# Optimization experiments

Measured on AMD Instinct MI355X. Metric: run time of the kernel, lower is better.

Reference implementation:

```python
import math
import jax, jax.numpy as jnp
from jax import lax

D_MODEL = 2048
BATCH = 2
SEQ = 4096
DEPTH = 2

GRID_W = 64
CTX_LEN = 256
N_MIXERS = 2
N_MLA_LAYERS = (DEPTH + N_MIXERS - 1) // N_MIXERS
N_HYENA_LAYERS = DEPTH // N_MIXERS
NORM_EPS = 1e-6
MLA_HEADS = 16
MLA_Q_RANK = 512
MLA_KV_RANK = 256
MLA_NOPE_DIM = 128
MLA_ROPE_DIM = 64
MLA_V_DIM = 128
MLA_IN_DIM = MLA_Q_RANK + MLA_KV_RANK + MLA_ROPE_DIM
ROPE_THETA = 10000.0
Q_BLOCK = 128
HYENA_ORDER = 2
HYENA_SHORT = 3
HYENA_BANDS = 16
HYENA_EMB = 1 + 2 * HYENA_BANDS
HYENA_FILTER_WIDTH = 64
HYENA_TARGET = 1e-2
HYENA_FAST_PCT = 0.3
HYENA_SLOW_PCT = 1.5
N_EXPERTS = 16
EC_CAPACITY_FACTOR = 2
EXPERT_FF = 1024


F32 = jnp.float32


def rmsnorm(x, g):
    x32 = x.astype(F32)
    y = x32 * lax.rsqrt(jnp.mean(x32 * x32, axis=-1, keepdims=True) + NORM_EPS)
    return (y * g.astype(F32)).astype(x.dtype)


def ada_modulation(cvec, w, b):
    m = jax.nn.silu(cvec) @ w + b
    return m.reshape(cvec.shape[0], 6, D_MODEL)


def modulate(h, shift, scale):
    return h * (1 + scale[:, None, :]) + shift[:, None, :]


def axial_rope_tables(rows):
    row = jnp.broadcast_to(jnp.arange(rows)[:, None], (rows, GRID_W)).reshape(-1).astype(F32)
    col = jnp.broadcast_to(jnp.arange(GRID_W)[None, :], (rows, GRID_W)).reshape(-1).astype(F32)
    n_freq = MLA_ROPE_DIM // 4
    inv = ROPE_THETA ** (-jnp.arange(n_freq, dtype=F32) / n_freq)
    ang = jnp.concatenate([row[:, None] * inv, col[:, None] * inv], axis=-1)
    return jnp.cos(ang), jnp.sin(ang)


def apply_rope(x, cos, sin):
    half = MLA_ROPE_DIM // 2
    x32 = x.astype(F32)
    x1, x2 = x32[..., :half], x32[..., half:]
    out = jnp.concatenate([x1 * cos - x2 * sin, x2 * cos + x1 * sin], axis=-1)
    return out.astype(x.dtype)


def mla_latents(h, w_in, g_q, g_kv, w_uq, w_ukv, with_queries):
    B, L, _ = h.shape
    if with_queries:
        proj = h @ w_in
        cq, rest = proj[..., :MLA_Q_RANK], proj[..., MLA_Q_RANK:]
    else:
        rest = h @ w_in[:, MLA_Q_RANK:]
    ckv, k_rope = rest[..., :MLA_KV_RANK], rest[..., MLA_KV_RANK:]
    kv = (rmsnorm(ckv, g_kv) @ w_ukv).reshape(B, L, MLA_HEADS, MLA_NOPE_DIM + MLA_V_DIM)
    k_nope, v = kv[..., :MLA_NOPE_DIM], kv[..., MLA_NOPE_DIM:]
    if with_queries:
        q = (rmsnorm(cq, g_q) @ w_uq).reshape(B, L, MLA_HEADS, MLA_NOPE_DIM + MLA_ROPE_DIM)
        return k_nope, k_rope, v, q[..., :MLA_NOPE_DIM], q[..., MLA_NOPE_DIM:]
    return k_nope, k_rope, v


def block_attention(q_nope, q_rope, k_nope, k_rope, v):
    B, L = q_nope.shape[:2]
    nb = L // Q_BLOCK
    scale = (MLA_NOPE_DIM + MLA_ROPE_DIM) ** -0.5

    def split(t):
        return jnp.moveaxis(t.reshape((B, nb, Q_BLOCK) + t.shape[2:]), 1, 0)

    def one_block(args):
        qn, qr = args
        s = jnp.einsum('bqhd,bkhd->bhqk', qn, k_nope) + jnp.einsum('bqhr,bkr->bhqk', qr, k_rope)
        p = jax.nn.softmax(s.astype(F32) * scale, axis=-1).astype(v.dtype)
        return jnp.einsum('bhqk,bkhd->bqhd', p, v)

    o = lax.map(one_block, (split(q_nope), split(q_rope)))
    return jnp.moveaxis(o, 0, 1).reshape(B, L, MLA_HEADS * MLA_V_DIM)


def mla_mixer(h, h_c, rows, ctx_out, w_in, g_q, g_kv, w_uq, w_ukv, w_o):
    cos, sin = axial_rope_tables(rows)
    kn, kr, v, qn, qr = mla_latents(h, w_in, g_q, g_kv, w_uq, w_ukv, True)
    qr = apply_rope(qr, cos[:, None, :], sin[:, None, :])
    kr = apply_rope(kr, cos, sin)
    ctx_side = mla_latents(h_c, w_in, g_q, g_kv, w_uq, w_ukv, ctx_out)
    kn_c, kr_c, v_c = ctx_side[0], ctx_side[1], ctx_side[2]
    o = block_attention(qn, qr,
                        jnp.concatenate([kn, kn_c], axis=1),
                        jnp.concatenate([kr, kr_c], axis=1),
                        jnp.concatenate([v, v_c], axis=1))
    y = o @ w_o
    y_c = None
    if ctx_out:
        y_c = block_attention(ctx_side[3], ctx_side[4], kn_c, kr_c, v_c) @ w_o
    return y, y_c


def hyena_filters(L, w1, b1, w2, b2, w3, b3, freq):
    t = jnp.arange(L, dtype=F32) / L
    w = 2 * math.pi * jnp.arange(L, dtype=F32) / L
    bands = jnp.linspace(1e-4, HYENA_BANDS - 1, HYENA_BANDS, dtype=F32)
    ang = w[:, None] * bands[None, :]
    z = jnp.concatenate([t[:, None], jnp.cos(ang), -jnp.sin(ang)], axis=-1)
    fr = freq.astype(F32)
    a = jnp.sin(fr * (z @ w1.astype(F32) + b1.astype(F32)))
    a = jnp.sin(fr * (a @ w2.astype(F32) + b2.astype(F32)))
    hf = (a @ w3.astype(F32) + b3.astype(F32)).reshape(L, HYENA_ORDER, 2, D_MODEL)
    max_decay = math.log(HYENA_TARGET) / HYENA_FAST_PCT
    min_decay = math.log(HYENA_TARGET) / HYENA_SLOW_PCT
    deltas = jnp.linspace(min_decay, max_decay, D_MODEL, dtype=F32)
    hf = hf * jnp.exp(-t[:, None] * jnp.abs(deltas))[:, None, None, :]
    fwd = hf[:, :, 0]
    bwd = hf[1:, :, 1][::-1]
    k2 = jnp.concatenate([fwd, jnp.zeros((1, HYENA_ORDER, D_MODEL), F32), bwd], axis=0)
    k2 = k2 * lax.rsqrt(jnp.sum(k2 * k2, axis=0, keepdims=True) + NORM_EPS)
    return jnp.fft.rfft(k2, axis=0)


def short_conv(u, w, b):
    L = u.shape[1]
    up = jnp.pad(u, ((0, 0), (1, 1), (0, 0)))
    return up[:, :L] * w[0] + up[:, 1:L + 1] * w[1] + up[:, 2:] * w[2] + b


def long_conv(z, kf, skip):
    L = z.shape[1]
    z32 = z.astype(F32)
    zf = jnp.fft.rfft(z32, n=2 * L, axis=1)
    y = jnp.fft.irfft(zf * kf[None], n=2 * L, axis=1)[:, :L]
    return (y + skip.astype(F32) * z32).astype(z.dtype)


def hyena_mixer(h, w_in, conv_w, conv_b, f_w1, f_b1, f_w2, f_b2, f_w3, f_b3, f_freq, skip, w_out):
    L = h.shape[1]
    u = short_conv(h @ w_in, conv_w, conv_b)
    v, x1, x2 = u[..., :D_MODEL], u[..., D_MODEL:2 * D_MODEL], u[..., 2 * D_MODEL:]
    kf = hyena_filters(L, f_w1, f_b1, f_w2, f_b2, f_w3, f_b3, f_freq)
    z = x1 * long_conv(v, kf[:, 0], skip[0])
    z = x2 * long_conv(z, kf[:, 1], skip[1])
    return z @ w_out


def expert_choice_ffn(h, w_router, w_gate, w_up, w_down):
    B, T, D = h.shape
    cap = EC_CAPACITY_FACTOR * T // N_EXPERTS
    aff = jax.nn.softmax((h @ w_router).astype(F32), axis=-1)
    g, idx = lax.top_k(jnp.swapaxes(aff, 1, 2), cap)
    xg = jax.vmap(lambda hb, ib: hb[ib])(h, idx)
    a = jnp.einsum('becd,edf->becf', xg, w_gate)
    u = jnp.einsum('becd,edf->becf', xg, w_up)
    y = jnp.einsum('becf,efd->becd', jax.nn.silu(a) * u, w_down) * g[..., None].astype(h.dtype)
    return jax.vmap(lambda ib, yb: jnp.zeros((T, D), h.dtype).at[ib.reshape(-1)].add(yb.reshape(-1, D)))(idx, y)


def setup_inputs(seed: int = 0) -> dict:
    key = jax.random.key(seed)
    ks = jax.random.split(key, 32)
    D, E, F = D_MODEL, N_EXPERTS, EXPERT_FF
    nm, nh = N_MLA_LAYERS, N_HYENA_LAYERS

    def nrm(k, shape, scale):
        return jax.random.normal(k, shape, F32) * scale

    return {
        'x': nrm(ks[0], (BATCH, SEQ, D), 1.0),
        'c': nrm(ks[1], (BATCH, D), 1.0),
        'ctx': nrm(ks[2], (BATCH, CTX_LEN, D), 1.0),
        'c_ctx': nrm(ks[3], (D,), 1.0),
        'ada_w': nrm(ks[4], (DEPTH, D, 6 * D), 0.5 * D ** -0.5),
        'ada_b': nrm(ks[5], (DEPTH, 6 * D), 0.01),
        'norm_g': 1.0 + nrm(ks[6], (DEPTH, 2, D), 0.01),
        'final_g': 1.0 + nrm(ks[7], (D,), 0.01),
        'mla_w_in': nrm(ks[8], (nm, D, MLA_IN_DIM), D ** -0.5),
        'mla_g_q': 1.0 + nrm(ks[9], (nm, MLA_Q_RANK), 0.01),
        'mla_g_kv': 1.0 + nrm(ks[10], (nm, MLA_KV_RANK), 0.01),
        'mla_w_uq': nrm(ks[11], (nm, MLA_Q_RANK, MLA_HEADS * (MLA_NOPE_DIM + MLA_ROPE_DIM)), MLA_Q_RANK ** -0.5),
        'mla_w_ukv': nrm(ks[12], (nm, MLA_KV_RANK, MLA_HEADS * (MLA_NOPE_DIM + MLA_V_DIM)), MLA_KV_RANK ** -0.5),
        'mla_w_o': nrm(ks[13], (nm, MLA_HEADS * MLA_V_DIM, D), (MLA_HEADS * MLA_V_DIM) ** -0.5),
        'hy_w_in': nrm(ks[14], (nh, D, 3 * D), D ** -0.5),
        'hy_conv_w': nrm(ks[15], (nh, HYENA_SHORT, 3 * D), 0.6),
        'hy_conv_b': nrm(ks[16], (nh, 3 * D), 0.01),
        'hy_f_w1': nrm(ks[17], (nh, HYENA_EMB, HYENA_FILTER_WIDTH), HYENA_EMB ** -0.5),
        'hy_f_b1': nrm(ks[18], (nh, HYENA_FILTER_WIDTH), 0.1),
        'hy_f_w2': nrm(ks[19], (nh, HYENA_FILTER_WIDTH, HYENA_FILTER_WIDTH), HYENA_FILTER_WIDTH ** -0.5),
        'hy_f_b2': nrm(ks[20], (nh, HYENA_FILTER_WIDTH), 0.1),
        'hy_f_w3': nrm(ks[21], (nh, HYENA_FILTER_WIDTH, HYENA_ORDER * 2 * D), HYENA_FILTER_WIDTH ** -0.5),
        'hy_f_b3': nrm(ks[22], (nh, HYENA_ORDER * 2 * D), 0.01),
        'hy_f_freq': 1.0 + nrm(ks[23], (nh, HYENA_FILTER_WIDTH), 0.1),
        'hy_skip': nrm(ks[24], (nh, HYENA_ORDER, D), 0.5),
        'hy_w_out': nrm(ks[25], (nh, D, D), D ** -0.5),
        'moe_w_router': nrm(ks[26], (DEPTH, D, E), D ** -0.5),
        'moe_w_gate': nrm(ks[27], (DEPTH, E, D, F), D ** -0.5),
        'moe_w_up': nrm(ks[28], (DEPTH, E, D, F), D ** -0.5),
        'moe_w_down': nrm(ks[29], (DEPTH, E, F, D), F ** -0.5),
    }


def reference(x, c, ctx, c_ctx, ada_w, ada_b, norm_g, final_g,
              mla_w_in, mla_g_q, mla_g_kv, mla_w_uq, mla_w_ukv, mla_w_o,
              hy_w_in, hy_conv_w, hy_conv_b, hy_f_w1, hy_f_b1, hy_f_w2, hy_f_b2,
              hy_f_w3, hy_f_b3, hy_f_freq, hy_skip, hy_w_out,
              moe_w_router, moe_w_gate, moe_w_up, moe_w_down):
    ROWS = x.shape[1] // GRID_W
    for i in range(DEPTH):
        kind = i % N_MIXERS
        m = i // N_MIXERS
        ctx_out = any(j % N_MIXERS == 0 for j in range(i + 1, DEPTH))
        ctx_in = ctx_out or kind == 0
        mod = ada_modulation(c, ada_w[i], ada_b[i])
        h = modulate(rmsnorm(x, norm_g[i, 0]), mod[:, 0], mod[:, 1])
        h_c, mod_c = None, None
        if ctx_in:
            mod_c = ada_modulation(c_ctx[None], ada_w[i], ada_b[i])
            h_c = modulate(rmsnorm(ctx, norm_g[i, 0]), mod_c[:, 0], mod_c[:, 1])
        if kind == 0:
            y, y_c = mla_mixer(h, h_c, ROWS, ctx_out, mla_w_in[m], mla_g_q[m], mla_g_kv[m],
                               mla_w_uq[m], mla_w_ukv[m], mla_w_o[m])
        else:
            hp = (hy_w_in[m], hy_conv_w[m], hy_conv_b[m], hy_f_w1[m], hy_f_b1[m], hy_f_w2[m],
                  hy_f_b2[m], hy_f_w3[m], hy_f_b3[m], hy_f_freq[m], hy_skip[m], hy_w_out[m])
            y = hyena_mixer(h, *hp)
            y_c = hyena_mixer(h_c, *hp) if ctx_out else None
        x = x + mod[:, 2][:, None, :] * y
# ... rest of the reference not shown
```

## Files before the change

### kernel.hip

```cpp
#include <hip/hip_runtime.h>
#include <cstdio>
#include <cstdint>
namespace pg8 {
#define PG8_LAS __attribute__((address_space(3)))
typedef unsigned short bf16_t;
typedef short bf16x8 __attribute__((ext_vector_type(8)));
typedef float f32x4 __attribute__((ext_vector_type(4)));
typedef unsigned u32x4 __attribute__((ext_vector_type(4)));
constexpr int BM = 256, BK = 64, HALF = 128, HTB = HALF * BK * 2  , STAGE_BYTES = 8 * HTB, NXCD = 8, WGM = 8;

__host__ __device__ __forceinline__ int lds_byte(int r, int c) { const int st = (r >> 4) * 2 + (c >> 5), rr = r & 15, cc = c & 31, ob = rr * 64 + cc * 2; return st * 1024 + (ob ^ (((ob >> 9) & 1) << 5)); }
__host__ __device__ __forceinline__ void stage_rc(int b, int& R, int& C) { const int st = b / 1024, sb = b % 1024, swz = sb ^ (((sb >> 9) & 1) << 5); R = (st >> 1) * 16 + swz / 64; C = (st & 1) * 32 + (swz % 64) / 2; }
__host__ __device__ __forceinline__ int perm32(int rho) { const int n = rho >> 4, i = rho & 15; return 8 * (i >> 2) + 4 * n + (i & 3); }

struct Unit { int pm, pn; };
struct Gemm { const bf16_t* A; const bf16_t* Bt; int M, N, K; };

struct StaticOrder {
    int nM, nN, nwg, G, c;
    __host__ __device__ void init(int M, int N, int G_, int c_) { nM = M / BM; nN = N / BM; nwg = nM * nN; G = G_; c = c_; }
    __host__ __device__ bool next(int i, Unit& u) const {
        const long L = (long)i * G + c; if (L >= nwg) return false;
        int wgid = (int)L; { const int q = nwg / NXCD, r = nwg % NXCD, xcd = wgid % NXCD, off = wgid / NXCD; wgid = (xcd < r ? xcd * (q + 1) : r * (q + 1) + (xcd - r) * q) + off; }
        const int nig = WGM * nN, gid = wgid / nig, fm = gid * WGM, gsz = (nM - fm) < WGM ? (nM - fm) : WGM;
// ... 357 lines not shown
__device__ __forceinline__ const float* arg_in(int i) {
    const __attribute__((address_space(4))) unsigned long long* ka = (const __attribute__((address_space(4))) unsigned long long*)__builtin_amdgcn_kernarg_segment_ptr();
    asm volatile("" : "+s"(ka));
    return (const float*)(const __attribute__((address_space(1))) float*)ka[i];
}
#define WSP(T, off) ((T*)(F.ws + (off)))

__device__ __forceinline__ int uq_srccol(int n) { const int hh = n / 192, jj = n - hh * 192; if (jj < 128) return n; const int r = jj - 128; return hh * 192 + 128 + (r >> 1) + 32 * (r & 1); }
template <bool VEC>
__device__ __forceinline__ void transpose_item(const float* src, int N, int c0, int k0, bf16* dst, int K, LAS float* scr, int lane) {
    if constexpr (VEC) {
        const float* s = src + (size_t)k0 * N + c0 + (lane & 15) * 4;
        f32x4 v[16];
#pragma unroll
        for (int i = 0; i < 16; ++i) v[i] = __builtin_nontemporal_load((const f32x4*)(s + (size_t)(4 * i + (lane >> 4)) * N));
#pragma unroll
        for (int i = 0; i < 16; ++i) { LAS float* d = scr + (4 * i + (lane >> 4)) * 65 + (lane & 15) * 4; d[0] = v[i][0]; d[1] = v[i][1]; d[2] = v[i][2]; d[3] = v[i][3]; }
    } else {
        const int sc = uq_srccol(c0 + lane);
        const float* s = src + (size_t)k0 * N + sc;
#pragma unroll 16
        for (int kk = 0; kk < 64; ++kk) scr[kk * 65 + lane] = s[(size_t)kk * N];
    }
    LDS_WAIT(); asm volatile("" ::: "memory");
    const int c = lane & 7;
#pragma unroll
    for (int jj = 0; jj < 8; ++jj) { const int n = (lane >> 3) + 8 * jj; const LAS float* s = scr + (8 * c) * 65 + n;
        v4u o; o.x = pk2(s[0 * 65], s[1 * 65]); o.y = pk2(s[2 * 65], s[3 * 65]); o.z = pk2(s[4 * 65], s[5 * 65]); o.w = pk2(s[6 * 65], s[7 * 65]);
        *(v4u*)(dst + (size_t)n * K + k0 + 8 * c) = o; }
    LDS_WAIT(); asm volatile("" ::: "memory");
}
__device__ __forceinline__ float silu_f(float x) { return x / (1.0f + __expf(-x)); }

constexpr int CI0 = 32 * 13, CI1 = 8 * 48, CI2 = 4 * 64, CI3 = 32 * 32, CI4 = 32 * 32, CI5 = 32 * 96, CI_DENSE = CI0 + CI1 + CI2 + CI3 + CI4 + CI5, CI_GU = 16 * 1024, CI_D = 16 * 512;
__device__ __forceinline__ void convert_dense(Frame& F) {
    const int lane = opq(F.tid) & 63;
    const int gw = F.vcu * NWAVES + F.wave, NGW = F.G * NWAVES;
    LAS float* scr = (LAS float*)(F.lds + F.wave * 16640);
#pragma unroll 1
    for (int it = gw; it < CI_DENSE; it += NGW) {
        int r = it; const float* src; int N, c0, k0, K; bf16* dst; bool vec = true;
        if (r < CI0) { const int kb = r / 13, nb = r % 13; src = arg_in(8); N = INDIM; c0 = nb * 64; k0 = kb * 64; K = DM; dst = WSP(bf16, WS_WIN) + (size_t)nb * 64 * DM; }
        else if ((r -= CI0) < CI1) { const int kb = r / 48, nb = r % 48; src = arg_in(11); N = QW; c0 = nb * 64; k0 = kb * 64; K = QRANK; dst = WSP(bf16, WS_WUQ) + (size_t)nb * 64 * QRANK; vec = false; }
        else if ((r -= CI1) < CI2) { const int kb = r / 64, nb = r % 64; src = arg_in(12); N = KVW; c0 = nb * 64; k0 = kb * 64; K = KVRANK; dst = WSP(bf16, WS_WUKV) + (size_t)nb * 64 * KVRANK; }
        else if ((r -= CI2) < CI3) { const int kb = r / 32, nb = r % 32; src = arg_in(13); N = DM; c0 = nb * 64; k0 = kb * 64; K = DM; dst = WSP(bf16, WS_WO) + (size_t)nb * 64 * DM; }
        else if ((r -= CI3) < CI4) { const int kb = r / 32, nb = r % 32; src = arg_in(25); N = DM; c0 = nb * 64; k0 = kb * 64; K = DM; dst = WSP(bf16, WS_HYWOUT) + (size_t)nb * 64 * DM; }
        else { r -= CI4; const int kb = r / 96, nb = r % 96; src = arg_in(14); N = 3 * DM; c0 = nb * 64; k0 = kb * 64; K = DM; dst = WSP(bf16, WS_HYWIN) + (size_t)nb * 64 * DM; }
        if (vec) transpose_item<true>(src, N, c0, k0, dst, K, scr, lane); else transpose_item<false>(src, N, c0, k0, dst, K, scr, lane);
    }
}
__device__ __forceinline__ void convert_moe(Frame& F, int layer) {
    const int lane = opq(F.tid) & 63;
    const int gw = F.vcu * NWAVES + F.wave, NGW = F.G * NWAVES;
    LAS float* scr = (LAS float*)(F.lds + F.wave * 16640);
    __syncthreads();
    const float* wg = arg_in(27) + (size_t)layer * NE * DM * FFD; const float* wu = arg_in(28) + (size_t)layer * NE * DM * FFD; const float* wd = arg_in(29) + (size_t)layer * NE * FFD * DM;
    bf16* dgu = WSP(bf16, WS_WGU) + (size_t)layer * NE * 2048 * DM; bf16* dd = WSP(bf16, WS_WD) + (size_t)layer * NE * 2048 * FFD;
#pragma unroll 1
    for (int it = gw; it < CI_GU + CI_D; it += NGW) {
        int r = it; const float* src; int N, c0, k0, K; bf16* dst;
        if (r < CI_GU) { const int ex = r >> 10, q = r & 1023, kb = q >> 5, nb = q & 31;
            src = (((nb >> 1) & 1) ? wu : wg) + (size_t)ex * DM * FFD; N = FFD; c0 = (nb >> 2) * 128 + (nb & 1) * 64; k0 = kb * 64; K = DM; dst = dgu + ((size_t)ex * 2048 + nb * 64) * DM; }
        else { r -= CI_GU; const int ex = r >> 9, q = r & 511, kb = q >> 5, nb = q & 31;
            src = wd + (size_t)ex * FFD * DM; N = DM; c0 = nb * 64; k0 = kb * 64; K = FFD; dst = dd + ((size_t)ex * 2048 + nb * 64) * FFD; }
        transpose_item<true>(src, N, c0, k0, dst, K, scr, lane);
    }
    __syncthreads();
}
__device__ __forceinline__ void p0_prologue(Frame& F) {
    const int lane = opq(F.tid) & 63;
#ifndef NO_PA
    convert_dense(F);
#endif
    __syncthreads();
#ifndef NO_PB
    {
        LAS float* sv = (LAS float*)F.lds;
        LAS float* part = sv + 3 * DM;
        { const float* cin = arg_in(1); const float* cctx = arg_in(3);
        for (int i = F.tid; i < 3 * DM; i += 512) { const float cv = i < 2 * DM ? cin[i] : cctx[i - 2 * DM]; sv[i] = silu_f(cv); } }
        __syncthreads();
        float* mod = WSP(float, WS_MOD); const float* adaw = arg_in(4); const float* adab = arg_in(5);
        const int q = F.tid % 24, kg = F.tid / 24;
        for (int un = F.vcu; un < 256; un += F.G) {
            const int layer = un >> 7, n0 = (un & 127) * 96;
            const float* W = adaw + (size_t)layer * DM * 6 * DM + n0 + q * 4;
            f32x4 a0 = {0.f, 0.f, 0.f, 0.f}, a1 = a0, a2 = a0;
            if (kg < 21) {
#pragma unroll 8
                for (int k = kg; k < DM; k += 21) { const f32x4 w = *(const f32x4*)(W + (size_t)k * (6 * DM)); a0 += sv[k] * w; a1 += sv[DM + k] * w; a2 += sv[2 * DM + k] * w; }
                LAS float* pp = part + kg * 288 + q * 4;
                *(LAS f32x4*)pp = a0; *(LAS f32x4*)(pp + 96) = a1; *(LAS f32x4*)(pp + 192) = a2;
            }
            __syncthreads();
            if (F.tid < 288) { const int m = F.tid / 96, nn = F.tid % 96; float s = adab[(size_t)layer * 6 * DM + n0 + nn];
#pragma unroll
                for (int g = 0; g < 21; ++g) s += part[g * 288 + F.tid];
                mod[((size_t)layer * 3 + m) * 6 * DM + n0 + nn] = s; }
            __syncthreads();
        }
    }
#endif
    __syncthreads();
#ifndef NO_PC
    {
// ... 215 lines not shown
        }
    }
}
__device__ __forceinline__ void p15_transpose(Frame& F) {
    const int lane = opq(F.tid) & 63;
    const int gw = F.vcu * NWAVES + F.wave, NGW = F.G * NWAVES;
    const bf16* ZT = WSP(bf16, WS_ZT); bf16* Z = WSP(bf16, WS_Z);
    LAS bf16* scr = (LAS bf16*)(F.lds + F.wave * 8704);
    for (int tl = gw; tl < (DM / 64) * (MX / 64); tl += NGW) {
        const int dt = tl & 31, tt = tl >> 5;
#pragma unroll
        for (int i = 0; i < 8; ++i) { const int d = 8 * i + (lane >> 3); const v4u w = *(const v4u*)(ZT + (size_t)(dt * 64 + d) * MX + tt * 64 + (lane & 7) * 8);
            LAS bf16* p = scr + d * 68 + (lane & 7) * 8; *(LAS v2u*)p = (v2u){w.x, w.y}; *(LAS v2u*)(p + 4) = (v2u){w.z, w.w}; }
        LDS_WAIT(); asm volatile("" ::: "memory");
#pragma unroll
        for (int i = 0; i < 8; ++i) { const int tk = 8 * i + (lane >> 3), d0 = (lane & 7) * 8; unsigned short h[8];
#pragma unroll
            for (int q = 0; q < 8; ++q) h[q] = scr[(d0 + q) * 68 + tk];
            v4u o; o.x = h[0] | ((unsigned)h[1] << 16); o.y = h[2] | ((unsigned)h[3] << 16); o.z = h[4] | ((unsigned)h[5] << 16); o.w = h[6] | ((unsigned)h[7] << 16);
            *(v4u*)(Z + (size_t)(tt * 64 + tk) * DM + dt * 64 + d0) = o; }
        LDS_WAIT(); asm volatile("" ::: "memory");
    }
}

namespace att {
constexpr int NW = 8, QBLK = 32, KVBLK = 64, KROW = 384  ;
constexpr float SCALE = 0.07216878364870322f;
constexpr float THR = 8.f;
#ifndef ATT_SDEPTH
#define ATT_SDEPTH 1
#endif
constexpr int SDEPTH = ATT_SDEPTH;
constexpr int SHM_V = KVBLK * 128 * 2, SHM_K = KVBLK * KROW, SHM_QR = 2 * SHM_V + 2 * SHM_K + NW * 64 * 4  , SHM_ATTN = SHM_QR + NW * 4096;
#define KSWZ(row, colB) ((row) * 384 + ((colB) ^ (((row) & 7) << 4)))
#define SBAR() __builtin_amdgcn_sched_barrier(0)
__device__ __forceinline__ int crow(int r, int hi) { return (r & 3) + 8 * (r >> 2) + 4 * hi; }
__device__ __forceinline__ void partialSM(f32x16& p0, f32x16& p1, float& m_reg, float& mn, float& alpha) {
  constexpr float C = SCALE * 1.4426950408889634f;
  float pmax = p0[0];
#pragma unroll
  for (int r = 1; r < 16; ++r) pmax = fmaxf(pmax, p0[r]);
#pragma unroll
  for (int r = 0; r < 16; ++r) pmax = fmaxf(pmax, p1[r]);
  { auto rr = __builtin_amdgcn_permlane32_swap(__float_as_uint(pmax), __float_as_uint(pmax), false, false);
    pmax = fmaxf(__uint_as_float(rr[0]), __uint_as_float(rr[1])); }
  if (__builtin_expect(__all(pmax - m_reg <= THR / SCALE), 1)) { mn = m_reg; alpha = 1.f; }
  else { mn = fmaxf(m_reg, pmax); alpha = __builtin_amdgcn_exp2f((m_reg - mn) * C); m_reg = mn; }
  const float mnC = -mn * C;
#pragma unroll
  for (int r = 0; r < 16; ++r) p0[r] = fmaf(p0[r], C, mnC);
#pragma unroll
  for (int r = 0; r < 16; ++r) p1[r] = fmaf(p1[r], C, mnC);
#pragma unroll
  for (int r = 0; r < 16; ++r) p0[r] = __builtin_amdgcn_exp2f(p0[r]);
}
__device__ __forceinline__ void finishSM(f32x16& p0, f32x16& p1, float alpha, float& l_reg, bf16x8& pa0, bf16x8& pa1, bf16x8& pa2, bf16x8& pa3) {
#pragma unroll
  for (int r = 0; r < 16; ++r) p1[r] = __builtin_amdgcn_exp2f(p1[r]);
  float ps = 0;
#pragma unroll
  for (int r = 0; r < 16; ++r) ps += p0[r];
#pragma unroll
  for (int r = 0; r < 16; ++r) ps += p1[r];
  { auto rr = __builtin_amdgcn_permlane32_swap(__float_as_uint(ps), __float_as_uint(ps), false, false);
    ps = __uint_as_float(rr[0]) + __uint_as_float(rr[1]); }
  l_reg = l_reg * alpha + ps;
#define PK4(P, BASE, OUT) do { unsigned a0 = pk2(P[BASE + 0], P[BASE + 1]), a1 = pk2(P[BASE + 2], P[BASE + 3]);   \
// ... 20 lines not shown
  s16x4 r; asm volatile("ds_read_b64_tr_b16 %0, %1 offset:%2" : "=&v"(r) : "v"(vb), "i"(OFF) : "memory"); return r;
}
template <int D0> __device__ __forceinline__ void pv_one(f32x16& od, int vb, bf16x8 pa0, bf16x8 pa1, bf16x8 pa2, bf16x8 pa3) {
  const s16x4 l0 = tr_read<v_rd_off(D0, 0, 0)>(vb), h0 = tr_read<v_rd_off(D0, 0, 1)>(vb), l1 = tr_read<v_rd_off(D0, 1, 0)>(vb), h1 = tr_read<v_rd_off(D0, 1, 1)>(vb);
  const s16x4 l2 = tr_read<v_rd_off(D0, 2, 0)>(vb), h2 = tr_read<v_rd_off(D0, 2, 1)>(vb), l3 = tr_read<v_rd_off(D0, 3, 0)>(vb), h3 = tr_read<v_rd_off(D0, 3, 1)>(vb);
  asm volatile("s_waitcnt lgkmcnt(0)" ::: "memory"); SBAR();
#define PKV(L, H) (bf16x8){L[0], L[1], L[2], L[3], H[0], H[1], H[2], H[3]}
  od = __builtin_amdgcn_mfma_f32_32x32x16_bf16(pa0, PKV(l0, h0), od, 0, 0, 0);
  od = __builtin_amdgcn_mfma_f32_32x32x16_bf16(pa1, PKV(l1, h1), od, 0, 0, 0);
  od = __builtin_amdgcn_mfma_f32_32x32x16_bf16(pa2, PKV(l2, h2), od, 0, 0, 0);
  od = __builtin_amdgcn_mfma_f32_32x32x16_bf16(pa3, PKV(l3, h3), od, 0, 0, 0);
#undef PKV
}
__device__ __forceinline__ void pv_d0(f32x16* o, int vb, bf16x8 pa0, bf16x8 pa1, bf16x8 pa2, bf16x8 pa3) {
  pv_one<0>(o[0], vb, pa0, pa1, pa2, pa3); pv_one<1>(o[1], vb, pa0, pa1, pa2, pa3); pv_one<2>(o[2], vb, pa0, pa1, pa2, pa3); pv_one<3>(o[3], vb, pa0, pa1, pa2, pa3);
}
__device__ __forceinline__ void attn_body(const bf16* __restrict__ Qb, const bf16* __restrict__ Kn, const bf16* __restrict__ Kr, const bf16* __restrict__ Vh, bf16* __restrict__ Ob, int seq, char* lds) {
  constexpr int LDQ = 3072, LDK = 4096, LDR = 64, LDO = 2048;
  const int tid = threadIdx.x, wid = tid >> 6, lane = tid & 63, r32 = lane & 31, hi = lane >> 5;
  char* V_lds = lds; char* K_lds = lds + 2 * SHM_V;
  float* ws = (float*)(lds + 2 * SHM_V + 2 * SHM_K) + wid * 64; float* li_l = ws; float* al_l = ws + 32;
  float m_reg = -1e30f, l_reg = 0; f32x16 o[4] = {}; bf16x8 qr[8];
  char* qL = lds + SHM_QR + wid * 4096 + lane * 16;
  const bf16* Qw = Qb + (unsigned)((wid * QBLK + r32) * LDQ + hi * 8);
#pragma unroll
  for (int d0 = 0; d0 < 8; ++d0) qr[d0] = *reinterpret_cast<const bf16x8*>(Qw + d0 * 16);
#pragma unroll
  for (int d0 = 8; d0 < 12; ++d0) *reinterpret_cast<bf16x8*>(qL + (d0 - 8) * 1024) = *reinterpret_cast<const bf16x8*>(Qw + d0 * 16);
  const int sr = tid >> 4, sc = (tid & 15) * 8, vst0 = v_st(sr, sc), vst1 = v_st(32 + sr, sc);
  const int rr = tid >> 3, rc = (tid & 7) * 8;
  const unsigned o_s0 = (unsigned)(sr * LDK + sc), o_s1 = (unsigned)((32 + sr) * LDK + sc), o_r = (unsigned)(rr * LDR + rc);
  int kb[4];
#pragma unroll
  for (int q = 0; q < 4; ++q) kb[q] = r32 * 384 + ((q * 32 + hi * 16) ^ ((r32 & 7) << 4));
  const int vb0 = (int)(uintptr_t)V_lds + v_rd_base(lane);
  struct { bf16x8 vs0, vs1, ks0, ks1, kr0; } sr_[SDEPTH];
#define SLOAD(i, k0) do { const bf16* Vt = Vh + (size_t)(k0) * LDK; const bf16* Kt = Kn + (size_t)(k0) * LDK; const bf16* Rt = Kr + (size_t)(k0) * LDR; \
    sr_[i].vs0 = *(const bf16x8*)(Vt + o_s0); sr_[i].vs1 = *(const bf16x8*)(Vt + o_s1); sr_[i].ks0 = *(const bf16x8*)(Kt + o_s0); sr_[i].ks1 = *(const bf16x8*)(Kt + o_s1); \
    sr_[i].kr0 = *(const bf16x8*)(Rt + o_r); } while (0)
#define SWRITE(b, i) do { *(bf16x8*)(V_lds + (b) * SHM_V + vst0) = sr_[i].vs0; *(bf16x8*)(V_lds + (b) * SHM_V + vst1) = sr_[i].vs1; const int kc = sc * 2;               \
    *(bf16x8*)(K_lds + (b) * SHM_K + KSWZ(sr, kc)) = sr_[i].ks0; *(bf16x8*)(K_lds + (b) * SHM_K + KSWZ(32 + sr, kc)) = sr_[i].ks1;                       \
    *(bf16x8*)(K_lds + (b) * SHM_K + KSWZ(rr, 256 + rc * 2)) = sr_[i].kr0; } while (0)
#define SWAIT() do { if constexpr (SDEPTH == 2) asm volatile("s_waitcnt vmcnt(5)" ::: "memory"); else asm volatile("s_waitcnt vmcnt(0)" ::: "memory"); } while (0)
#define RESC(a) do { if (__any((a) < 1.f)) { if (hi == 0) al_l[r32] = (a); asm volatile("s_waitcnt lgkmcnt(0)" ::: "memory"); \
    _Pragma("unroll") for (int d = 0; d < 4; ++d) _Pragma("unroll") for (int r = 0; r < 16; ++r) o[d][r] *= al_l[crow(r, hi)]; } } while (0)
  f32x16 pA0, pA1, pB0, pB1; float mnA, mnB, alA, alB; bf16x8 pa0, pa1, pa2, pa3; const int NT = seq / KVBLK;
  constexpr int SE = 0, SO = SDEPTH - 1;
  SLOAD(SE, 0); asm volatile("s_waitcnt vmcnt(0)" ::: "memory"); SWRITE(0, SE); __syncthreads();
  qkt(pA0, pA1, K_lds, qr, qL, kb); partialSM(pA0, pA1, m_reg, mnA, alA);
  SLOAD(SO, KVBLK); if constexpr (SDEPTH == 2) { if (2 < NT) SLOAD(SE, 2 * KVBLK); }
  SWAIT(); SWRITE(1, SO); __syncthreads();
  for (int j = 1; j + 1 < NT; j += 2) {
    SBAR(); qkt(pB0, pB1, K_lds + SHM_K, qr, qL, kb);
    finishSM(pA0, pA1, alA, l_reg, pa0, pa1, pa2, pa3); SBAR();
    SLOAD(SO, (j + SDEPTH) * KVBLK); SBAR();
    pv_d0(o, vb0, pa0, pa1, pa2, pa3); partialSM(pB0, pB1, m_reg, mnB, alB);
    __syncthreads(); SWAIT(); SWRITE(0, SE);
    RESC(alB); __syncthreads();
    SBAR(); qkt(pA0, pA1, K_lds, qr, qL, kb);
    finishSM(pB0, pB1, alB, l_reg, pa0, pa1, pa2, pa3); SBAR();
    if (SDEPTH == 1 || j + 3 < NT) SLOAD(SE, (j + 1 + SDEPTH) * KVBLK); SBAR();
    pv_d0(o, vb0 + SHM_V, pa0, pa1, pa2, pa3); partialSM(pA0, pA1, m_reg, mnA, alA);
    __syncthreads(); SWAIT(); SWRITE(1, SO);
    RESC(alA); __syncthreads();
  }
  SBAR(); qkt(pB0, pB1, K_lds + SHM_K, qr, qL, kb);
  finishSM(pA0, pA1, alA, l_reg, pa0, pa1, pa2, pa3); SBAR();
  pv_d0(o, vb0, pa0, pa1, pa2, pa3); partialSM(pB0, pB1, m_reg, mnB, alB);
  __syncthreads(); RESC(alB);
  finishSM(pB0, pB1, alB, l_reg, pa0, pa1, pa2, pa3); SBAR();
  pv_d0(o, vb0 + SHM_V, pa0, pa1, pa2, pa3);
  if (hi == 0) li_l[r32] = l_reg; asm volatile("s_waitcnt lgkmcnt(0)" ::: "memory");
  float rli[16];
#pragma unroll
  for (int r = 0; r < 16; ++r) rli[r] = __builtin_amdgcn_rcpf(li_l[crow(r, hi)]);
  bf16* Ow = Ob + (size_t)(wid * QBLK) * LDO;
#pragma unroll
  for (int r = 0; r < 16; ++r) { const int orow = crow(r, hi);
#pragma unroll
    for (int d0 = 0; d0 < 4; ++d0) Ow[(unsigned)(orow * LDO + d0 * 32 + r32)] = (bf16)(pk2(o[d0][r] * rli[r], 0.f) & 0xffffu); }
#undef SLOAD
#undef SWRITE
#undef SWAIT
#undef RESC
}
}
__device__ __forceinline__ void p6_attention(Frame& F) {
    const bf16* Q = WSP(bf16, WS_Q); const bf16* KV = WSP(bf16, WS_KV); const bf16* KR = WSP(bf16, WS_KROPE); bf16* O = WSP(bf16, WS_O);
    const int nun = NB * NH * (SEQ / 256);
    for (int i = 0; ; ++i) {
        int bh, qb;
        if (F.G == 256) { if (i >= 2) break; const int x = blockIdx.x & 7, j = blockIdx.x >> 3; bh = (i * 8 + x) * 2 + (j >> 4); qb = j & 15; }
        else { const int L = i * F.G + (int)blockIdx.x; if (L >= nun) break; bh = L >> 4; qb = L & 15; }
        const int b = bh >> 4, h = bh & 15;
        __syncthreads();
        att::attn_body(Q + ((size_t)b * LT + qb * 256) * QW + h * 192, KV + (size_t)b * LT * KVW + h * 256, KR + (size_t)b * LT * 64, KV + (size_t)b * LT * KVW + h * 256 + 128,
                       O + ((size_t)b * SEQ + qb * 256) * DM + h * 128, LT, (char*)F.ldsg);
    }
    __syncthreads();
}

namespace hy {
typedef float cpx __attribute__((ext_vector_type(2)));
__device__ __forceinline__ cpx cmul(cpx a, cpx b) { return (cpx){a.x * b.x - a.y * b.y, a.x * b.y + a.y * b.x}; }
__device__ __forceinline__ cpx cmulc(cpx a, cpx b) { return (cpx){a.x * b.x + a.y * b.y, a.y * b.x - a.x * b.y}; }
__device__ __forceinline__ cpx cadd(cpx a, cpx b) { return a + b; }
__device__ __forceinline__ cpx csub(cpx a, cpx b) { return a - b; }
template <int S> __device__ __forceinline__ cpx mul_i(cpx a) { return S < 0 ? (cpx){a.y, -a.x} : (cpx){-a.y, a.x}; }
template <int S> __device__ __forceinline__ void dft4(cpx& x0, cpx& x1, cpx& x2, cpx& x3) {
    const cpx t0 = cadd(x0, x2), t1 = csub(x0, x2), t2 = cadd(x1, x3), t3 = mul_i<S>(csub(x1, x3));
    x0 = cadd(t0, t2); x2 = csub(t0, t2); x1 = cadd(t1, t3); x3 = csub(t1, t3);
}
template <int S> __device__ __forceinline__ cpx tw16(cpx a, int m) {
    constexpr float C1 = 0.9238795325112867f, S1 = 0.3826834323650898f, R = 0.7071067811865476f;
    cpx w;
    switch (m) { case 0: return a; case 1: w = (cpx){C1, -S1}; break; case 2: w = (cpx){R, -R}; break; case 3: w = (cpx){S1, -C1}; break; case 4: w = (cpx){0.f, -1.f}; break; case 6: w = (cpx){-R, -R}; break; default: w = (cpx){-C1, S1}; break; }
    if (S > 0) w.y = -w.y;
    return cmul(a, w);
}
template <int S> __device__ __forceinline__ void dft16(cpx (&v)[16]) {
#pragma unroll
    for (int a = 0; a < 4; ++a) { dft4<S>(v[a], v[a + 4], v[a + 8], v[a + 12]);
#pragma unroll
        for (int d = 1; d < 4; ++d) v[a + 4 * d] = tw16<S>(v[a + 4 * d], a * d); }
#pragma unroll
    for (int d = 0; d < 4; ++d) dft4<S>(v[4 * d], v[4 * d + 1], v[4 * d + 2], v[4 * d + 3]);
}
__device__ __forceinline__ constexpr int SL(int k) { return 4 * (k & 3) + (k >> 2); }
__device__ __forceinline__ int PI(int i) { return i + (i >> 4); }
typedef LAS cpx* lbuf;
typedef const LAS cpx* ltab;
__device__ __forceinline__ cpx tw_lookup(ltab T, int m) { return cmul(T[64 + (m >> 6)], T[m & 63]); }
// ... 125 lines not shown
        cpx vv[8];
        HY_CONV(0, rv, vv);
        const float sk0 = skip[d], sk1 = skip[DM + d];
        { HY_TW8();
#pragma unroll
        for (int i = 0; i < 8; ++i) { bufX[p0 + i] = vv[i]; bufX[4352 + p0 + i] = cmul(vv[i], tw8[i]); } }
        __syncthreads();
        conv_core<0>(bx, bw, A, ap, special, rs0, pw1, b2);
        Raw r2; HY_ISSUE(2, r2);
        { cpx x1c[8]; HY_CONV(1, r1, x1c); HY_TW8();
#pragma unroll
        for (int i = 0; i < 8; ++i) { const cpx ye = bufX[p0 + i], yo = bufX[4352 + p0 + i]; const cpx y = cadd(ye, cmulc(yo, tw8[i]));
            vv[i] = (cpx){x1c[i].x * (y.x + sk0 * vv[i].x), x1c[i].y * (y.y + sk0 * vv[i].y)};
            bufX[p0 + i] = vv[i]; bufX[4352 + p0 + i] = cmul(vv[i], tw8[i]); } }
        __syncthreads();
        conv_core<1>(bx, bw, A, ap, special, rs1, pw1, b2);
        cpx x2c[8]; HY_CONV(2, r2, x2c); HY_TW8();
        unsigned ob0[4], ob1[4];
#pragma unroll
        for (int i = 0; i < 8; i += 2) { float z0[2], z1[2];
#pragma unroll
            for (int q = 0; q < 2; ++q) { const cpx ye = bufX[p0 + i + q], yo = bufX[4352 + p0 + i + q]; const cpx y = cadd(ye, cmulc(yo, tw8[i + q]));
                z0[q] = x2c[i + q].x * (y.x + sk1 * vv[i + q].x); z1[q] = x2c[i + q].y * (y.y + sk1 * vv[i + q].y); }
            ob0[i >> 1] = pk2(z0[0], z0[1]); ob1[i >> 1] = pk2(z1[0], z1[1]); }
        *(v4u*)(ZT + (size_t)d * MX + n0) = (v4u){ob0[0], ob0[1], ob0[2], ob0[3]};
        *(v4u*)(ZT + (size_t)d * MX + SEQ + n0) = (v4u){ob1[0], ob1[1], ob1[2], ob1[3]};
    }
    __syncthreads();
#undef HY_ISSUE
#undef HY_CONV
#undef HY_TW8
}

#ifndef MK_SINGLE
#define MK_SINGLE 1
#endif
struct Args { const float* in[30]; float* out; unsigned char* ws; int ph_lo, ph_hi; };
__global__ void __launch_bounds__(NWAVES * 64, 2) mk_fwd(Args args) {
    extern __shared__ __attribute__((aligned(16))) unsigned char lds[];
    Frame F;
    F.lds = (LAS unsigned char*)lds; F.ldsg = lds;
    F.tid = threadIdx.x; F.wave = __builtin_amdgcn_readfirstlane(F.tid >> 6);
    F.G = gridDim.x; { const int bx = blockIdx.x; F.vcu = (F.G % 8 == 0) ? (bx % 8) * (F.G / 8) + bx / 8 : bx; }
    F.out = args.out; F.ws = args.ws;
    volatile LAS unsigned* MISC = (volatile LAS unsigned*)(F.lds + MISC_OFF);
    if (F.tid < 32) MISC[F.tid] = 0u;
    __syncthreads();
    unsigned* ctl = (unsigned*)(F.ws + WS_CTL);
    XcdBarrier bar; bar.bar = ctl + CW_BAR; bar.x = 0; bar.st = nullptr;
    if (MK_SINGLE) bar = xcd_barrier_post(ctl + CW_BAR, MISC + 8);
    const int lo = args.ph_lo, hi = args.ph_hi;
#ifndef PH_MASK
#define PH_MASK 0x1fffff
#endif
#ifndef PROBE_DUP
#define PROBE_DUP 0
#endif
#define IN(k) (((PH_MASK >> (k)) & 1) && lo <= (k) && (k) < hi)
#define REP(k) for (int rep_ = 0; rep_ < (((PROBE_DUP >> (k)) & 1) ? 2 : 1); ++rep_)
#ifndef PROBE_XBAR
#define PROBE_XBAR 0
#endif
#define SEAM(k) do { if (MK_SINGLE && IN(k) && IN((k) + 1)) { xcd_barrier(bar); if (PROBE_XBAR) xcd_barrier(bar); } } while (0)
    using namespace pg8;
    const bf16_t* Hb = WSP(bf16_t, WS_H);
    float* mod = WSP(float, WS_MOD);

    if (IN(0)) REP(0) { p0_prologue(F); convert_moe(F, 0); convert_moe(F, 1); } SEAM(0);
    if (IN(1)) REP(1) { p1_norm0(F); } SEAM(1);
    if (IN(2)) REP(2) {
        Gemm g{Hb, WSP(bf16_t, WS_WIN), MT, INPAD, DM}; StaticOrder S; S.init(MT, INPAD, F.G, (int)blockIdx.x);
        EpiF32Plain E{WSP(float, WS_PROJ), INPAD, 0x7fffffff};
        gemm_phase<EpiF32Plain, StaticOrder, true, true>(F.lds, g, S, E);
        {
            __syncthreads();
            Gemm g2{WSP(bf16_t, WS_W3S), WSP(bf16_t, WS_A2S), 8192, 4096, 256}; HfOrder S2{F.G, (int)blockIdx.x, 136};
            EpiF32Plain E2{WSP(float, WS_HF), 4096, 15};
            gemm_phase<EpiF32Plain, HfOrder, true, true>(F.lds, g2, S2, E2);
        }
    } SEAM(2);
    if (IN(3)) REP(3) { p3_latent(F); } SEAM(3);
    if (IN(4)) REP(4) {
        { Gemm g{WSP(bf16_t, WS_CQN), WSP(bf16_t, WS_WUQ), MT, QW, QRANK}; StaticOrder S; S.init(MT, QW, F.G, (int)blockIdx.x);
          EpiQRope E{WSP(bf16_t, WS_Q), WSP(float, WS_CS)};
          gemm_phase<EpiQRope, StaticOrder, true, true>(F.lds, g, S, E); }
        __syncthreads();
        { Gemm g{WSP(bf16_t, WS_CKVN), WSP(bf16_t, WS_WUKV), MT, KVW, KVRANK}; StaticOrder S; S.init(MT, KVW, F.G, (int)blockIdx.x);
          EpiBf16Plain E{WSP(bf16_t, WS_KV), KVW, 0x7fffffff};
          gemm_phase<EpiBf16Plain, StaticOrder, true, true>(F.lds, g, S, E); }
    } SEAM(4);
    if (IN(5)) REP(5) { p6_attention(F); } SEAM(5);
    if (IN(6)) REP(6) {
        Gemm g{WSP(bf16_t, WS_O), WSP(bf16_t, WS_WO), MX, DM, DM}; StaticOrder S; S.init(MX, DM, F.G, (int)blockIdx.x);
        EpiResid E{arg_in(0), WSP(float, WS_X1), mod + 2 * DM, 6 * DM};
        gemm_phase<EpiResid, StaticOrder, true, true>(F.lds, g, S, E);
    } SEAM(6);
#define MOE_PHASES(layer, pb) \
    if (IN(pb)) REP(pb) { p8_norm_router(F, layer); } SEAM(pb); \
    if (IN((pb) + 1)) REP((pb) + 1) { p9_select_gather(F); } SEAM((pb) + 1); \
    if (IN((pb) + 2)) REP((pb) + 2) {     \
        Gemm g{WSP(bf16_t, WS_XG), WSP(bf16_t, WS_WGU) + (size_t)(layer) * NE * 2048 * DM, MROWS, 2048, DM}; MoeOrder S{F.G, (int)blockIdx.x}; \
// ... 55 lines not shown
```

Measured before the change: 2.104 ms.

## Defer late weight conversions into attention phase and double-buffer transpose loads

Splits the fp32-to-bf16 weight transposition into an early part (weights needed before attention) and a late part (output projection, Hyena and MoE weights). The late part now runs inside the attention phase, staggered across blocks in three slots, so its memory traffic overlaps attention compute instead of occupying the prologue. The late conversion loop is software-pipelined with two register buffers and nontemporal loads. The K-tile LDS swizzle in attention is also changed to reduce bank conflicts. The risk is that blocks running conversion delay attention and skew load balance across the phase barrier.

```diff
diff --git a/kernel.hip b/kernel.hip
--- a/kernel.hip
+++ b/kernel.hip
@@ -413,45 +413,72 @@
 }
 __device__ __forceinline__ float silu_f(float x) { return x / (1.0f + __expf(-x)); }
 
-constexpr int CI0 = 32 * 13, CI1 = 8 * 48, CI2 = 4 * 64, CI3 = 32 * 32, CI4 = 32 * 32, CI5 = 32 * 96, CI_DENSE = CI0 + CI1 + CI2 + CI3 + CI4 + CI5, CI_GU = 16 * 1024, CI_D = 16 * 512;
-__device__ __forceinline__ void convert_dense(Frame& F) {
+constexpr int CI0 = 32 * 13, CI1 = 8 * 48, CI2 = 4 * 64, CI_EARLY = CI0 + CI1 + CI2;
+constexpr int CI3 = 32 * 32, CI4 = 32 * 32, CI5 = 32 * 96, CI_GU = 32 * 1024, CI_D = 32 * 512, CI_LATE = CI3 + CI4 + CI5 + CI_GU + CI_D;
+__device__ __forceinline__ void convert_early(Frame& F) {
     const int lane = opq(F.tid) & 63;
     const int gw = F.vcu * NWAVES + F.wave, NGW = F.G * NWAVES;
     LAS float* scr = (LAS float*)(F.lds + F.wave * 16640);
 #pragma unroll 1
-    for (int it = gw; it < CI_DENSE; it += NGW) {
+    for (int it = gw; it < CI_EARLY; it += NGW) {
         int r = it; const float* src; int N, c0, k0, K; bf16* dst; bool vec = true;
         if (r < CI0) { const int kb = r / 13, nb = r % 13; src = arg_in(8); N = INDIM; c0 = nb * 64; k0 = kb * 64; K = DM; dst = WSP(bf16, WS_WIN) + (size_t)nb * 64 * DM; }
         else if ((r -= CI0) < CI1) { const int kb = r / 48, nb = r % 48; src = arg_in(11); N = QW; c0 = nb * 64; k0 = kb * 64; K = QRANK; dst = WSP(bf16, WS_WUQ) + (size_t)nb * 64 * QRANK; vec = false; }
-        else if ((r -= CI1) < CI2) { const int kb = r / 64, nb = r % 64; src = arg_in(12); N = KVW; c0 = nb * 64; k0 = kb * 64; K = KVRANK; dst = WSP(bf16, WS_WUKV) + (size_t)nb * 64 * KVRANK; }
-        else if ((r -= CI2) < CI3) { const int kb = r / 32, nb = r % 32; src = arg_in(13); N = DM; c0 = nb * 64; k0 = kb * 64; K = DM; dst = WSP(bf16, WS_WO) + (size_t)nb * 64 * DM; }
-        else if ((r -= CI3) < CI4) { const int kb = r / 32, nb = r % 32; src = arg_in(25); N = DM; c0 = nb * 64; k0 = kb * 64; K = DM; dst = WSP(bf16, WS_HYWOUT) + (size_t)nb * 64 * DM; }
-        else { r -= CI4; const int kb = r / 96, nb = r % 96; src = arg_in(14); N = 3 * DM; c0 = nb * 64; k0 = kb * 64; K = DM; dst = WSP(bf16, WS_HYWIN) + (size_t)nb * 64 * DM; }
+        else { r -= CI1; const int kb = r / 64, nb = r % 64; src = arg_in(12); N = KVW; c0 = nb * 64; k0 = kb * 64; K = KVRANK; dst = WSP(bf16, WS_WUKV) + (size_t)nb * 64 * KVRANK; }
         if (vec) transpose_item<true>(src, N, c0, k0, dst, K, scr, lane); else transpose_item<false>(src, N, c0, k0, dst, K, scr, lane);
     }
 }
-__device__ __forceinline__ void convert_moe(Frame& F, int layer) {
+struct CvItem { const float* s; bf16* dst; int N, K; };
+__device__ __forceinline__ CvItem cv_decode_late(Frame& F, int it, int lane) {
+    int r = it; const float* src; int N, c0, k0, K; bf16* dst;
+    if (r < CI3) { const int kb = r / 32, nb = r % 32; src = arg_in(13); N = DM; c0 = nb * 64; k0 = kb * 64; K = DM; dst = WSP(bf16, WS_WO) + (size_t)nb * 64 * DM; }
+    else if ((r -= CI3) < CI4) { const int kb = r / 32, nb = r % 32; src = arg_in(25); N = DM; c0 = nb * 64; k0 = kb * 64; K = DM; dst = WSP(bf16, WS_HYWOUT) + (size_t)nb * 64 * DM; }
+    else if ((r -= CI4) < CI5) { const int kb = r / 96, nb = r % 96; src = arg_in(14); N = 3 * DM; c0 = nb * 64; k0 = kb * 64; K = DM; dst = WSP(bf16, WS_HYWIN) + (size_t)nb * 64 * DM; }
+    else if ((r -= CI5) < CI_GU) { const int le = r >> 10, q = r & 1023, kb = q >> 5, nb = q & 31;
+        src = (((nb >> 1) & 1) ? arg_in(28) : arg_in(27)) + (size_t)le * DM * FFD; N = FFD; c0 = (nb >> 2) * 128 + (nb & 1) * 64; k0 = kb * 64; K = DM; dst = WSP(bf16, WS_WGU) + ((size_t)le * 2048 + nb * 64) * DM; }
+    else { r -= CI_GU; const int le = r >> 9, q = r & 511, kb = q >> 5, nb = q & 31;
+        src = arg_in(29) + (size_t)le * FFD * DM; N = DM; c0 = nb * 64; k0 = kb * 64; K = FFD; dst = WSP(bf16, WS_WD) + ((size_t)le * 2048 + nb * 64) * FFD; }
+    CvItem d; d.s = src + (size_t)(k0 + (lane >> 4)) * N + c0 + (lane & 15) * 4; d.dst = dst + k0; d.N = N; d.K = K; return d;
+}
+__device__ __forceinline__ void cv_issue(const CvItem& d, f32x4 (&v)[16]) {
+#pragma unroll
+    for (int i = 0; i < 16; ++i) v[i] = __builtin_nontemporal_load((const f32x4*)(d.s + (size_t)(4 * i) * d.N));
+}
+__device__ __forceinline__ void cv_finish(const CvItem& d, const f32x4 (&v)[16], LAS float* scr, int lane) {
+#pragma unroll
+    for (int i = 0; i < 16; ++i) { LAS float* p = scr + (4 * i + (lane >> 4)) * 65 + (lane & 15) * 4; p[0] = v[i][0]; p[1] = v[i][1]; p[2] = v[i][2]; p[3] = v[i][3]; }
+    LDS_WAIT(); asm volatile("" ::: "memory");
+    const int c = lane & 7;
+#pragma unroll
+    for (int jj = 0; jj < 8; ++jj) { const int n = (lane >> 3) + 8 * jj; const LAS float* s = scr + (8 * c) * 65 + n;
+        v4u o; o.x = pk2(s[0 * 65], s[1 * 65]); o.y = pk2(s[2 * 65], s[3 * 65]); o.z = pk2(s[4 * 65], s[5 * 65]); o.w = pk2(s[6 * 65], s[7 * 65]);
+        *(v4u*)(d.dst + (size_t)n * d.K + 8 * c) = o; }
+    LDS_WAIT(); asm volatile("" ::: "memory");
+}
+__device__ __forceinline__ void convert_late(Frame& F) {
     const int lane = opq(F.tid) & 63;
     const int gw = F.vcu * NWAVES + F.wave, NGW = F.G * NWAVES;
     LAS float* scr = (LAS float*)(F.lds + F.wave * 16640);
     __syncthreads();
-    const float* wg = arg_in(27) + (size_t)layer * NE * DM * FFD; const float* wu = arg_in(28) + (size_t)layer * NE * DM * FFD; const float* wd = arg_in(29) + (size_t)layer * NE * FFD * DM;
-    bf16* dgu = WSP(bf16, WS_WGU) + (size_t)layer * NE * 2048 * DM; bf16* dd = WSP(bf16, WS_WD) + (size_t)layer * NE * 2048 * FFD;
+    int it = gw; CvItem da, db; f32x4 va[16], vb[16];
+    if (it < CI_LATE) { da = cv_decode_late(F, it, lane); cv_issue(da, va); }
 #pragma unroll 1
-    for (int it = gw; it < CI_GU + CI_D; it += NGW) {
-        int r = it; const float* src; int N, c0, k0, K; bf16* dst;
-        if (r < CI_GU) { const int ex = r >> 10, q = r & 1023, kb = q >> 5, nb = q & 31;
-            src = (((nb >> 1) & 1) ? wu : wg) + (size_t)ex * DM * FFD; N = FFD; c0 = (nb >> 2) * 128 + (nb & 1) * 64; k0 = kb * 64; K = DM; dst = dgu + ((size_t)ex * 2048 + nb * 64) * DM; }
-        else { r -= CI_GU; const int ex = r >> 9, q = r & 511, kb = q >> 5, nb = q & 31;
-            src = wd + (size_t)ex * FFD * DM; N = DM; c0 = nb * 64; k0 = kb * 64; K = FFD; dst = dd + ((size_t)ex * 2048 + nb * 64) * FFD; }
-        transpose_item<true>(src, N, c0, k0, dst, K, scr, lane);
+    while (it < CI_LATE) {
+        const int it2 = it + NGW; const bool h2 = it2 < CI_LATE;
+        if (h2) { db = cv_decode_late(F, it2, lane); cv_issue(db, vb); }
+        cv_finish(da, va, scr, lane);
+        if (!h2) break;
+        const int it3 = it2 + NGW; const bool h3 = it3 < CI_LATE;
+        if (h3) { da = cv_decode_late(F, it3, lane); cv_issue(da, va); }
+        cv_finish(db, vb, scr, lane);
+        it = it3;
     }
     __syncthreads();
 }
 __device__ __forceinline__ void p0_prologue(Frame& F) {
     const int lane = opq(F.tid) & 63;
 #ifndef NO_PA
-    convert_dense(F);
+    convert_early(F);
 #endif
     __syncthreads();
 #ifndef NO_PB
@@ -733,7 +760,7 @@
 #endif
 constexpr int SDEPTH = ATT_SDEPTH;
 constexpr int SHM_V = KVBLK * 128 * 2, SHM_K = KVBLK * KROW, SHM_QR = 2 * SHM_V + 2 * SHM_K + NW * 64 * 4  , SHM_ATTN = SHM_QR + NW * 4096;
-#define KSWZ(row, colB) ((row) * 384 + ((colB) ^ (((row) & 7) << 4)))
+#define KSWZ(row, colB) ((row) * 384 + ((colB) ^ ((((row) ^ (((row) >> 3) & 3)) & 7) << 4)))
 #define SBAR() __builtin_amdgcn_sched_barrier(0)
 __device__ __forceinline__ int crow(int r, int hi) { return (r & 3) + 8 * (r >> 2) + 4 * hi; }
 __device__ __forceinline__ void partialSM(f32x16& p0, f32x16& p1, float& m_reg, float& mn, float& alpha) {
@@ -820,7 +847,7 @@
   const unsigned o_s0 = (unsigned)(sr * LDK + sc), o_s1 = (unsigned)((32 + sr) * LDK + sc), o_r = (unsigned)(rr * LDR + rc);
   int kb[4];
 #pragma unroll
-  for (int q = 0; q < 4; ++q) kb[q] = r32 * 384 + ((q * 32 + hi * 16) ^ ((r32 & 7) << 4));
+  for (int q = 0; q < 4; ++q) kb[q] = KSWZ(r32, q * 32 + hi * 16);
   const int vb0 = (int)(uintptr_t)V_lds + v_rd_base(lane);
   struct { bf16x8 vs0, vs1, ks0, ks1, kr0; } sr_[SDEPTH];
 #define SLOAD(i, k0) do { const bf16* Vt = Vh + (size_t)(k0) * LDK; const bf16* Kt = Kn + (size_t)(k0) * LDK; const bf16* Rt = Kr + (size_t)(k0) * LDR; \
@@ -875,17 +902,21 @@
 }
 __device__ __forceinline__ void p6_attention(Frame& F) {
     const bf16* Q = WSP(bf16, WS_Q); const bf16* KV = WSP(bf16, WS_KV); const bf16* KR = WSP(bf16, WS_KROPE); bf16* O = WSP(bf16, WS_O);
+    const int cslot = (int)((blockIdx.x >> 3) % 3u);
+    if (cslot == 0) convert_late(F);
     const int nun = NB * NH * (SEQ / 256);
     for (int i = 0; ; ++i) {
         int bh, qb;
         if (F.G == 256) { if (i >= 2) break; const int x = blockIdx.x & 7, j = blockIdx.x >> 3; bh = (i * 8 + x) * 2 + (j >> 4); qb = j & 15; }
         else { const int L = i * F.G + (int)blockIdx.x; if (L >= nun) break; bh = L >> 4; qb = L & 15; }
         const int b = bh >> 4, h = bh & 15;
+        if (i == 1 && cslot == 1) convert_late(F);
         __syncthreads();
         att::attn_body(Q + ((size_t)b * LT + qb * 256) * QW + h * 192, KV + (size_t)b * LT * KVW + h * 256, KR + (size_t)b * LT * 64, KV + (size_t)b * LT * KVW + h * 256 + 128,
                        O + ((size_t)b * SEQ + qb * 256) * DM + h * 128, LT, (char*)F.ldsg);
     }
     __syncthreads();
+    if (cslot == 2) convert_late(F);
 }
 
 namespace hy {
@@ -1077,6 +1108,7 @@
 #undef HY_TW8
 }
 
+
 #ifndef MK_SINGLE
 #define MK_SINGLE 1
 #endif
@@ -1111,7 +1143,7 @@
     const bf16_t* Hb = WSP(bf16_t, WS_H);
     float* mod = WSP(float, WS_MOD);
 
-    if (IN(0)) REP(0) { p0_prologue(F); convert_moe(F, 0); convert_moe(F, 1); } SEAM(0);
+    if (IN(0)) REP(0) { p0_prologue(F); } SEAM(0);
     if (IN(1)) REP(1) { p1_norm0(F); } SEAM(1);
     if (IN(2)) REP(2) {
         Gemm g{Hb, WSP(bf16_t, WS_WIN), MT, INPAD, DM}; StaticOrder S; S.init(MT, INPAD, F.G, (int)blockIdx.x);
```

After: 2.030 ms. 1.04x faster.
